# Performance work log

Hardware: AMD Instinct MI355X
Metric: run time of the kernel (lower is better)

The kernel has to match this reference:

```python
"""Hybrid decoder trunk: DEPTH macaron layers, each with parallel gated token mixers.

Per layer l:
  x = x + 0.5 * SwiGLU_1(RMSNorm(x))
  h = RMSNorm(x)
  p = h @ W_in   (one combined projection; columns partitioned among all mixers + branch gates)
  A = sliding-window GQA (window 128, rotary, per-head attention sinks), banded 128-query blocks
  B = multi-scale causal pooling (windows 2/4/8/16 per channel group, mean minus token), per-group linear, per-channel scale
  C = gated linear attention (low-rank data-dependent decay, chunked), per-head RMSNorm, swish output gate
  m = sum_b sigmoid(gate_b(h)) * (branch_b @ W_br_b)      (per-channel gates, one per branch)
  x = x + m @ W_out
  x = x + 0.5 * SwiGLU_2(RMSNorm(x))
out = RMSNorm(x)

Inputs: x (BATCH, SEQ, D_MODEL) float32, positions (BATCH, SEQ) int32, per-layer stacked weights.
Output: (BATCH, SEQ, D_MODEL).
"""
import jax, jax.numpy as jnp
from jax import lax

D_MODEL = 2048
BATCH = 4
SEQ = 2048
DEPTH = 4

ATT_HEADS = 12
ATT_KV_HEADS = 4
HEAD_DIM = 64
WINDOW = 128
ATT_BLOCK = 128
ROPE_THETA = 10000.0
ATT_Q_W = ATT_HEADS * HEAD_DIM
ATT_KV_W = ATT_KV_HEADS * HEAD_DIM
POOL_WINDOWS = (2, 4, 8, 16)
POOL_GROUPS = 4
POOL_GROUP_DIM = 192
POOL_WIDTH = POOL_GROUPS * POOL_GROUP_DIM
GLA_HEADS = 4
GLA_DK = 96
GLA_DV = 192
GLA_QK_W = GLA_HEADS * GLA_DK
GLA_V_W = GLA_HEADS * GLA_DV
GLA_LOWRANK = 16
GLA_TAU = 16.0
GLA_CHUNK = 64
N_BRANCH = 3
D_FF = 5632
EPS = 1e-6
W_IN_COLS = ATT_Q_W + 2 * ATT_KV_W + POOL_WIDTH + 2 * GLA_QK_W + 2 * GLA_V_W + GLA_LOWRANK + N_BRANCH * D_MODEL


def rms_norm(x, g):
    xf = x.astype(jnp.float32)
    y = xf * lax.rsqrt(jnp.mean(xf * xf, axis=-1, keepdims=True) + EPS)
    return (y * g.astype(jnp.float32)).astype(x.dtype)


def swiglu(h, wi, wo):
    a, b = jnp.split(h @ wi, 2, axis=-1)
    return (jax.nn.silu(a) * b) @ wo


def rope(x, positions):
    half = HEAD_DIM // 2
    inv_freq = ROPE_THETA ** (-jnp.arange(half, dtype=jnp.float32) / half)
    ang = positions.astype(jnp.float32)[..., None] * inv_freq
    cos = jnp.cos(ang)[:, :, None, :]
    sin = jnp.sin(ang)[:, :, None, :]
    xf = x.astype(jnp.float32)
    x1, x2 = xf[..., :half], xf[..., half:]
    out = jnp.concatenate([x1 * cos - x2 * sin, x2 * cos + x1 * sin], axis=-1)
    return out.astype(x.dtype)


def sliding_window_sink_attention(q, k, v, sinks):
    B, S, H, Dh = q.shape
    nb = S // ATT_BLOCK
    G = H // ATT_KV_HEADS
    qb = q.reshape(B, nb, ATT_BLOCK, ATT_KV_HEADS, G, Dh)
    kb = k.reshape(B, nb, ATT_BLOCK, ATT_KV_HEADS, Dh)
    vb = v.reshape(B, nb, ATT_BLOCK, ATT_KV_HEADS, Dh)
    pad = ((0, 0), (1, 0), (0, 0), (0, 0), (0, 0))
    kw = jnp.concatenate([jnp.pad(kb, pad)[:, :-1], kb], axis=2)
    vw = jnp.concatenate([jnp.pad(vb, pad)[:, :-1], vb], axis=2)
    s = jnp.einsum('bnqkgd,bnskd->bnkgqs', qb, kw, preferred_element_type=jnp.float32) * (HEAD_DIM ** -0.5)
    qi = jnp.arange(ATT_BLOCK)[:, None]
    si = jnp.arange(2 * ATT_BLOCK)[None, :]
    rel = ATT_BLOCK + qi - si
    band = (rel >= 0) & (rel < WINDOW)
    has_prev = (jnp.arange(nb) > 0)[:, None, None] | (si >= ATT_BLOCK)[None]
    mask = band[None] & has_prev
    s = jnp.where(mask[None, :, None, None], s, -jnp.inf)
    sink = sinks.astype(jnp.float32).reshape(ATT_KV_HEADS, G)[None, None, :, :, None, None]
    sink_col = jnp.broadcast_to(sink, s.shape[:-1] + (1,))
    p = jax.nn.softmax(jnp.concatenate([s, sink_col], axis=-1), axis=-1)[..., :-1]
    o = jnp.einsum('bnkgqs,bnskd->bnqkgd', p.astype(v.dtype), vw)
    return o.reshape(B, S, H * Dh)


def pool_mixer(u, w_pool, pool_scale):
    B, S, _ = u.shape
    uf = u.astype(jnp.float32)
    c = jnp.pad(jnp.cumsum(uf, axis=1), ((0, 0), (1, 0), (0, 0)))
    outs = []
    for gi, w in enumerate(POOL_WINDOWS):
        sl = slice(gi * POOL_GROUP_DIM, (gi + 1) * POOL_GROUP_DIM)
        cg = c[..., sl]
        upper = cg[:, 1:]
        lower = jnp.pad(cg, ((0, 0), (w - 1, 0), (0, 0)))[:, :S]
        cnt = jnp.minimum(jnp.arange(1, S + 1), w).astype(jnp.float32)[None, :, None]
        outs.append((upper - lower) / cnt - uf[..., sl])
    d = jnp.stack(outs, axis=2)
    y = jnp.einsum('bsgc,gcd->bsgd', d, w_pool.astype(jnp.float32)).reshape(B, S, POOL_WIDTH)
    return (y * pool_scale.astype(jnp.float32)).astype(u.dtype)


def gla_chunked(q, k, v, gk):
    B, S, H, dk = q.shape
    dv = v.shape[-1]
    nc = S // GLA_CHUNK

    def to_chunks(a):
        return a.reshape(B, nc, GLA_CHUNK, H, a.shape[-1]).transpose(1, 0, 3, 2, 4)

    q, k, v, gk = to_chunks(q * (GLA_DK ** -0.5)), to_chunks(k), to_chunks(v), to_chunks(gk)
    b = jnp.cumsum(gk, axis=3)
    b_last = b[..., -1:, :]
    q_t = q * jnp.exp(b)
    k_t = k * jnp.exp(-b)
    k_s = k * jnp.exp(b_last - b)
    causal = jnp.tril(jnp.ones((GLA_CHUNK, GLA_CHUNK), dtype=bool))
    a = jnp.where(causal, jnp.einsum('nbhid,nbhjd->nbhij', q_t, k_t), 0.0)
    o_intra = jnp.einsum('nbhij,nbhjv->nbhiv', a, v)

    def step(state, inp):
        qn, kn, vn, decay = inp
        o = jnp.einsum('bhid,bhdv->bhiv', qn, state)
        state = state * decay[:, :, 0, :, None] + jnp.einsum('bhjd,bhjv->bhdv', kn, vn)
        return state, o

    s0 = jnp.zeros((B, H, dk, dv), jnp.float32)
    _, o_inter = lax.scan(step, s0, (q_t, k_s, v, jnp.exp(b_last)))
    o = o_intra + o_inter
    return o.transpose(1, 0, 3, 2, 4).reshape(B, S, H, dv)


def hybrid_mixer(h, positions, w_in, b_gate, att_sinks, w_pool, pool_scale, w_gla_a2, b_gla_a,
                 gla_norm, w_br_att, w_br_pool, w_br_gla, w_out):
    B, S, _ = h.shape
    proj = h @ w_in
    sizes = [ATT_Q_W, ATT_KV_W, ATT_KV_W, POOL_WIDTH, GLA_QK_W, GLA_QK_W, GLA_V_W, GLA_V_W, GLA_LOWRANK]
    points, acc = [], 0
    for sz in sizes:
        acc += sz
        points.append(acc)
    qa, ka, va, pu, qg, kg, vg, og, lr, gate_logits = jnp.split(proj, points, axis=-1)

    qa = rope(qa.reshape(B, S, ATT_HEADS, HEAD_DIM), positions)
    ka = rope(ka.reshape(B, S, ATT_KV_HEADS, HEAD_DIM), positions)
    va = va.reshape(B, S, ATT_KV_HEADS, HEAD_DIM)
    y_att = sliding_window_sink_attention(qa, ka, va, att_sinks)

    y_pool = pool_mixer(pu, w_pool, pool_scale)

    f32 = jnp.float32
    gk = jax.nn.log_sigmoid((lr @ w_gla_a2).astype(f32) + b_gla_a.astype(f32)) / GLA_TAU
    o = gla_chunked(qg.astype(f32).reshape(B, S, GLA_HEADS, GLA_DK),
                    kg.astype(f32).reshape(B, S, GLA_HEADS, GLA_DK),
                    vg.astype(f32).reshape(B, S, GLA_HEADS, GLA_DV),
                    gk.reshape(B, S, GLA_HEADS, GLA_DK))
    o = o * lax.rsqrt(jnp.mean(o * o, axis=-1, keepdims=True) + EPS)
    o = o.reshape(B, S, GLA_V_W) * gla_norm.astype(f32) * jax.nn.silu(og.astype(f32))
    y_gla = o.astype(h.dtype)

    gates = jax.nn.sigmoid(gate_logits.astype(f32) + b_gate.astype(f32)).reshape(B, S, N_BRANCH, D_MODEL)
    merged = (gates[:, :, 0] * (y_att @ w_br_att).astype(f32)
              + gates[:, :, 1] * (y_pool @ w_br_pool).astype(f32)
              + gates[:, :, 2] * (y_gla @ w_br_gla).astype(f32))
    return merged.astype(h.dtype) @ w_out


def setup_inputs(seed: int = 0) -> dict:
    key = jax.random.key(seed)
    ks = jax.random.split(key, 24)
    L, D, F = DEPTH, D_MODEL, D_FF

    def nrm(k, shape, scale):
        return jax.random.normal(k, shape, jnp.float32) * scale

    def gain(k, shape):
        return 1.0 + 0.02 * jax.random.normal(k, shape, jnp.float32)

    offsets = jax.random.randint(ks[1], (BATCH, 1), 0, 4096, dtype=jnp.int32)
    positions = offsets + jnp.arange(SEQ, dtype=jnp.int32)[None, :]
    return {
        "x": jax.random.normal(ks[0], (BATCH, SEQ, D), jnp.float32),
        "positions": positions,
        "norm_ffn1": gain(ks[2], (L, D)),
        "ffn1_wi": nrm(ks[3], (L, D, 2 * F), D ** -0.5),
        "ffn1_wo": nrm(ks[4], (L, F, D), F ** -0.5),
        "norm_mix": gain(ks[5], (L, D)),
        "w_in": nrm(ks[6], (L, D, W_IN_COLS), D ** -0.5),
        "b_gate": nrm(ks[7], (L, N_BRANCH * D), 0.02),
        "att_sinks": nrm(ks[8], (L, ATT_HEADS), 0.5),
        "w_pool": nrm(ks[9], (L, POOL_GROUPS, POOL_GROUP_DIM, POOL_GROUP_DIM), POOL_GROUP_DIM ** -0.5),
        "pool_scale": gain(ks[10], (L, POOL_WIDTH)),
        "w_gla_a2": nrm(ks[11], (L, GLA_LOWRANK, GLA_QK_W), GLA_LOWRANK ** -0.5),
        "b_gla_a": nrm(ks[12], (L, GLA_QK_W), 0.1),
        "gla_norm": gain(ks[13], (L, GLA_V_W)),
        "w_br_att": nrm(ks[14], (L, ATT_Q_W, D), ATT_Q_W ** -0.5),
        "w_br_pool": nrm(ks[15], (L, POOL_WIDTH, D), POOL_WIDTH ** -0.5),
        "w_br_gla": nrm(ks[16], (L, GLA_V_W, D), GLA_V_W ** -0.5),
        "w_out": nrm(ks[17], (L, D, D), D ** -0.5),
        "norm_ffn2": gain(ks[18], (L, D)),
        "ffn2_wi": nrm(ks[19], (L, D, 2 * F), D ** -0.5),
        "ffn2_wo": nrm(ks[20], (L, F, D), F ** -0.5),
        "norm_final": gain(ks[21], (D,)),
    }


def reference(x, positions, norm_ffn1, ffn1_wi, ffn1_wo, norm_mix, w_in, b_gate, att_sinks, w_pool,
              pool_scale, w_gla_a2, b_gla_a, gla_norm, w_br_att, w_br_pool, w_br_gla, w_out,
              norm_ffn2, ffn2_wi, ffn2_wo, norm_final):
    for l in range(DEPTH):
        x = x + 0.5 * swiglu(rms_norm(x, norm_ffn1[l]), ffn1_wi[l], ffn1_wo[l])
        h = rms_norm(x, norm_mix[l])
        x = x + hybrid_mixer(h, positions, w_in[l], b_gate[l], att_sinks[l], w_pool[l], pool_scale[l],
                             w_gla_a2[l], b_gla_a[l], gla_norm[l], w_br_att[l], w_br_pool[l],
                             w_br_gla[l], w_out[l])
        x = x + 0.5 * swiglu(rms_norm(x, norm_ffn2[l]), ffn2_wi[l], ffn2_wo[l])
    return rms_norm(x, norm_final)
```

## Files before the change

### kernel.hip

```cpp
#include <hip/hip_runtime.h>
#include <cstdio>
#include <cstdint>
#include <cmath>
namespace pg8 {
#define PG8_LAS __attribute__((address_space(3)))
typedef unsigned short bf16_t;
typedef short bf16x8 __attribute__((ext_vector_type(8)));
typedef float f32x4 __attribute__((ext_vector_type(4)));
typedef unsigned u32x4 __attribute__((ext_vector_type(4)));
constexpr int BM = 256, BK = 64, HALF = 128, HTB = HALF * BK * 2  , STAGE_BYTES = 8 * HTB, NXCD = 8, WGM = 8;

__host__ __device__ __forceinline__ int lds_byte(int r, int c) { const int st = (r >> 4) * 2 + (c >> 5), rr = r & 15, cc = c & 31, ob = rr * 64 + cc * 2; return st * 1024 + (ob ^ (((ob >> 9) & 1) << 5)); }
__host__ __device__ __forceinline__ void stage_rc(int b, int& R, int& C) { const int st = b / 1024, sb = b % 1024, swz = sb ^ (((sb >> 9) & 1) << 5); R = (st >> 1) * 16 + swz / 64; C = (st & 1) * 32 + (swz % 64) / 2; }
__host__ __device__ __forceinline__ int perm32(int rho) { const int n = rho >> 4, i = rho & 15; return 8 * (i >> 2) + 4 * n + (i & 3); }

__host__ __device__ __forceinline__ size_t blk_off(int r, int c, int C) { return ((size_t)(r >> 6) * (size_t)(C >> 6) + (size_t)(c >> 6)) * 4096 + (size_t)(r & 63) * 64 + (size_t)(c & 63); }
struct Unit { int pm, pn, seg; };
struct Gemm { const bf16_t* A; const bf16_t* Bt; int M, N, K; size_t segA = 0, segB = 0; };

struct StaticOrder {
    int nM, nN, nwg, G, c;
    __host__ __device__ void init(int M, int N, int G_, int c_) { nM = M / BM; nN = N / BM; nwg = nM * nN; G = G_; c = c_; }
    __host__ __device__ bool next(int i, Unit& u) const {
        const long L = (long)i * G + c; if (L >= nwg) return false;
// ... 515 lines not shown
            for (int j = 0; j < 8; ++j) { q1[j] = x1[j] * cc[j] - x2[j] * ss[j]; q2[j] = x2[j] * cc[j] + x1[j] * ss[j]; }
            w1.x = pk2(q1[0], q1[1]); w1.y = pk2(q1[2], q1[3]); w1.z = pk2(q1[4], q1[5]); w1.w = pk2(q1[6], q1[7]);
            w2.x = pk2(q2[0], q2[1]); w2.y = pk2(q2[2], q2[3]); w2.z = pk2(q2[4], q2[5]); w2.w = pk2(q2[6], q2[7]); }
        *(LAS v4u*)(Ks + kk * 72 + 8 * c4) = w1; *(LAS v4u*)(Ks + kk * 72 + 32 + 8 * c4) = w2; }
    for (int idx = tid; idx < 256 * 8; idx += 512) { const int ch = idx >> 8, kk = idx & 255;
        v4u w = (v4u){0u, 0u, 0u, 0u};
        if (kk >= kk0) w = *(const v4u*)(PROJ + (size_t)(tok0 + kk) * NPROJ + C_VA + kvh * 64 + ch * 8);
        LAS bf16* vp = VT + (ch * 8) * 264 + kk;
        vp[0 * 264] = (bf16)(w.x & 0xffffu); vp[1 * 264] = (bf16)(w.x >> 16); vp[2 * 264] = (bf16)(w.y & 0xffffu); vp[3 * 264] = (bf16)(w.y >> 16);
        vp[4 * 264] = (bf16)(w.z & 0xffffu); vp[5 * 264] = (bf16)(w.z >> 16); vp[6 * 264] = (bf16)(w.w & 0xffffu); vp[7 * 264] = (bf16)(w.w >> 16); }
    const int wave = __builtin_amdgcn_readfirstlane(tid >> 6), lane = tid & 63, g = lane >> 4, c = lane & 15;
    v4u qlo, qhi, nlo, nhi; f32x4 qc0, qc1, qs0, qs1, nc0, nc1, ns0, ns1;
#define ATT_LOADQ(LO, HI, C0, C1, S0, S1, ti_) do { const int id_ = 3 * wave + (ti_), hq_ = kvh * 3 + (id_ >> 3); const size_t t_ = (size_t)(b * SEQ + 128 * blk + 16 * (id_ & 7) + c); \
        LO = *(const v4u*)(PROJ + t_ * NPROJ + C_QA + hq_ * 64 + 8 * g); HI = *(const v4u*)(PROJ + t_ * NPROJ + C_QA + hq_ * 64 + 32 + 8 * g); \
        C0 = *(const f32x4*)(COS + t_ * 32 + 8 * g); C1 = *(const f32x4*)(COS + t_ * 32 + 8 * g + 4); S0 = *(const f32x4*)(SIN + t_ * 32 + 8 * g); S1 = *(const f32x4*)(SIN + t_ * 32 + 8 * g + 4); } while (0)
    ATT_LOADQ(qlo, qhi, qc0, qc1, qs0, qs1, 0);
    __syncthreads();
#pragma unroll 1
    for (int ti = 0; ti < 3; ++ti) {
        const int id = 3 * wave + ti, gq = id >> 3, qt = id & 7, hq = kvh * 3 + gq, qi = 16 * qt + c, kb0 = qt >> 1;
        const size_t t = (size_t)(b * SEQ + 128 * blk + qi);
        if (ti + 1 < 3) ATT_LOADQ(nlo, nhi, nc0, nc1, ns0, ns1, ti + 1);
        bf16x8_t qb[2];
        { const float x1[8] = {bflo(qlo.x), bfhi(qlo.x), bflo(qlo.y), bfhi(qlo.y), bflo(qlo.z), bfhi(qlo.z), bflo(qlo.w), bfhi(qlo.w)};
          const float x2[8] = {bflo(qhi.x), bfhi(qhi.x), bflo(qhi.y), bfhi(qhi.y), bflo(qhi.z), bfhi(qhi.z), bflo(qhi.w), bfhi(qhi.w)};
          const float cc[8] = {qc0.x, qc0.y, qc0.z, qc0.w, qc1.x, qc1.y, qc1.z, qc1.w}, ss[8] = {qs0.x, qs0.y, qs0.z, qs0.w, qs1.x, qs1.y, qs1.z, qs1.w};
          float q1[8], q2[8];
#pragma unroll
          for (int j = 0; j < 8; ++j) { q1[j] = (x1[j] * cc[j] - x2[j] * ss[j]) * 0.125f; q2[j] = (x2[j] * cc[j] + x1[j] * ss[j]) * 0.125f; }
          v4u w1, w2; w1.x = pk2(q1[0], q1[1]); w1.y = pk2(q1[2], q1[3]); w1.z = pk2(q1[4], q1[5]); w1.w = pk2(q1[6], q1[7]);
          w2.x = pk2(q2[0], q2[1]); w2.y = pk2(q2[2], q2[3]); w2.z = pk2(q2[4], q2[5]); w2.w = pk2(q2[6], q2[7]);
          qb[0] = __builtin_bit_cast(bf16x8_t, w1); qb[1] = __builtin_bit_cast(bf16x8_t, w2); }
        bf16x8_t kf[10][2];
#pragma unroll
        for (int kt = 0; kt < 10; ++kt)
#pragma unroll
            for (int ks = 0; ks < 2; ++ks) kf[kt][ks] = *(const LAS bf16x8_t*)(Ks + (32 * kb0 + 16 * kt + c) * 72 + 32 * ks + 8 * g);
        __builtin_amdgcn_sched_barrier(0);
        f32x4 st[10];
#pragma unroll
        for (int kt = 0; kt < 10; ++kt) { f32x4 acc = (f32x4){0.f, 0.f, 0.f, 0.f};
#pragma unroll
            for (int ks = 0; ks < 2; ++ks) acc = __builtin_amdgcn_mfma_f32_16x16x32_bf16(kf[kt][ks], qb[ks], acc, 0, 0, 0);
            st[kt] = acc; }
        v2u vlo[5][4], vhi[5][4];
#pragma unroll
        for (int ks = 0; ks < 5; ++ks)
#pragma unroll
            for (int dt = 0; dt < 4; ++dt) { const LAS bf16* vr = VT + (16 * dt + c) * 264 + 32 * (kb0 + ks) + 4 * g; vlo[ks][dt] = *(const LAS v2u*)vr; vhi[ks][dt] = *(const LAS v2u*)(vr + 16); }
        const float sink = sinks[hq];
        float m = sink;
#pragma unroll
        for (int kt = 0; kt < 10; ++kt)
#pragma unroll
            for (int r = 0; r < 4; ++r) { const int kk = 32 * kb0 + 16 * kt + 4 * g + r; const bool ok = (kk >= qi + 1) && (kk <= qi + 128) && (kk >= kk0);
                st[kt][r] = ok ? st[kt][r] : -1e30f; m = fmaxf(m, st[kt][r]); }
        m = fmaxf(m, __shfl_xor(m, 16)); m = fmaxf(m, __shfl_xor(m, 32));
        float l = 0.f;
#pragma unroll
        for (int kt = 0; kt < 10; ++kt)
#pragma unroll
            for (int r = 0; r < 4; ++r) { const float p = (st[kt][r] > -1e29f) ? __expf(st[kt][r] - m) : 0.f; st[kt][r] = p; l += p; }
        l += __shfl_xor(l, 16); l += __shfl_xor(l, 32);
        l += __expf(sink - m);
        f32x4 o[4];
#pragma unroll
        for (int dt = 0; dt < 4; ++dt) o[dt] = (f32x4){0.f, 0.f, 0.f, 0.f};
#pragma unroll
        for (int ks = 0; ks < 5; ++ks) { v4u pw; pw.x = pk2(st[2 * ks][0], st[2 * ks][1]); pw.y = pk2(st[2 * ks][2], st[2 * ks][3]); pw.z = pk2(st[2 * ks + 1][0], st[2 * ks + 1][1]); pw.w = pk2(st[2 * ks + 1][2], st[2 * ks + 1][3]);
            const bf16x8_t pb = __builtin_bit_cast(bf16x8_t, pw);
#pragma unroll
            for (int dt = 0; dt < 4; ++dt) { const v4u aw = (v4u){vlo[ks][dt].x, vlo[ks][dt].y, vhi[ks][dt].x, vhi[ks][dt].y};
                o[dt] = __builtin_amdgcn_mfma_f32_16x16x32_bf16(__builtin_bit_cast(bf16x8_t, aw), pb, o[dt], 0, 0, 0); } }
        const float inv = 1.0f / l;
#pragma unroll
        for (int dt = 0; dt < 4; ++dt) { v2u w; w.x = pk2(o[dt][0] * inv, o[dt][1] * inv); w.y = pk2(o[dt][2] * inv, o[dt][3] * inv);
            *(v2u*)(YA + pg8::blk_off((int)t, hq * 64 + 16 * dt + 4 * g, BRW)) = w; }
        qlo = nlo; qhi = nhi; qc0 = nc0; qc1 = nc1; qs0 = ns0; qs1 = ns1;
    }
#undef ATT_LOADQ
    __syncthreads();
}

__device__ __forceinline__ void pool_unit(LAS unsigned char* lds, const bf16* PROJ, const bf16* WPT, bf16* YP, int u) {
    int tid = threadIdx.x; asm volatile("" : "+v"(tid));
    const int tile = u >> 2, gp = u & 3, w = 2 << gp;
    const int t0 = tile * 64, s0 = t0 & (SEQ - 1);
    LAS float* U = (LAS float*)lds;
    LAS bf16* DA = (LAS bf16*)(U + 79 * 192);
    for (int idx = tid; idx < 79 * 24; idx += 512) { const int rr = idx / 24, cq = idx - rr * 24; const int srel = s0 - 15 + rr;
        v4u w = (v4u){0u, 0u, 0u, 0u}; if (srel >= 0) w = *(const v4u*)(PROJ + (size_t)(t0 - 15 + rr) * NPROJ + C_PU + gp * 192 + cq * 8);
        *(LAS f32x4*)(U + rr * 192 + cq * 8) = (f32x4){bflo(w.x), bfhi(w.x), bflo(w.y), bfhi(w.y)}; *(LAS f32x4*)(U + rr * 192 + cq * 8 + 4) = (f32x4){bflo(w.z), bfhi(w.z), bflo(w.w), bfhi(w.w)}; }
    __syncthreads();
    for (int idx = tid; idx < 8 * 192; idx += 512) { const int run = idx / 192, c = idx - run * 192, tokb = 8 * run;
        int sq = s0 + tokb; int cnt = (sq + 1) < w ? (sq + 1) : w;
        float sum = 0.f; for (int j = 0; j < cnt; ++j) sum += U[(15 + tokb - j) * 192 + c];
        DA[tokb * 200 + c] = (bf16)f2bf(sum / (float)cnt - U[(15 + tokb) * 192 + c]);
#pragma unroll
        for (int i = 1; i < 8; ++i) { const int tok = tokb + i; sq = s0 + tok; const float ut = U[(15 + tok) * 192 + c];
            sum += ut; if (sq >= w) sum -= U[(15 + tok - w) * 192 + c];
            cnt = (sq + 1) < w ? (sq + 1) : w;
            DA[tok * 200 + c] = (bf16)f2bf(sum / (float)cnt - ut); } }
    __syncthreads();
    {
        const int wave = __builtin_amdgcn_readfirstlane(tid >> 6), lane = tid & 63, g = lane >> 4, c = lane & 15, mt = wave & 3, nh = wave >> 2;
        bf16x8_t db[6];
#pragma unroll
        for (int ks = 0; ks < 6; ++ks) db[ks] = *(const LAS bf16x8_t*)(DA + (16 * mt + c) * 200 + 32 * ks + 8 * g);
        const bf16* wbase = WPT + (size_t)gp * 192 * 192;
#pragma unroll 3
        for (int ni = 0; ni < 6; ++ni) { const int nt = 6 * nh + ni;
            f32x4 acc = (f32x4){0.f, 0.f, 0.f, 0.f};
#pragma unroll
            for (int ks = 0; ks < 6; ++ks) { const bf16x8_t a = *(const bf16x8_t*)(wbase + (size_t)(16 * nt + c) * 192 + 32 * ks + 8 * g);
                acc = __builtin_amdgcn_mfma_f32_16x16x32_bf16(a, db[ks], acc, 0, 0, 0); }
            v2u wv; wv.x = pk2(acc[0], acc[1]); wv.y = pk2(acc[2], acc[3]);
            *(v2u*)(YP + pg8::blk_off(t0 + 16 * mt + c, gp * 192 + 16 * nt + 4 * g, BRW)) = wv; }
    }
    __syncthreads();
}

constexpr size_t GP_QT = 0, GP_KST = 12288, GP_A = 24576, GP_VT = 32768, GP_DEC = 57344, GP_ITEM = 57856;
__device__ __forceinline__ void gla_pre_item(LAS unsigned char* lds, const bf16* PROJ, const float* A2, const float* ba, unsigned char* GPRE, int item) {
    int tid = threadIdx.x; asm volatile("" : "+v"(tid));
    const int bh = item >> 5, ch = item & 31, b = bh >> 2, h = bh & 3;
    const size_t tok0 = (size_t)(b * SEQ + ch * 64);
    unsigned char* gp = GPRE + (size_t)item * GP_ITEM;
    LAS float* LRs = (LAS float*)lds;
    LAS float* A2s = LRs + 64 * 16;
    LAS float* Bs = A2s + 16 * 96;
    LAS bf16* QTs = (LAS bf16*)(Bs + 64 * 96);
    LAS bf16* KTs = QTs + 64 * 104;
    LAS bf16* KSTs = KTs + 64 * 104;
    LAS bf16* VTs = KSTs + 96 * 72;
    if (tid < 128) { const int t = tid >> 1, hq = tid & 1; const v4u w = *(const v4u*)(PROJ + (tok0 + t) * NPROJ + C_LR + hq * 8);
        *(LAS f32x4*)(LRs + t * 16 + hq * 8) = (f32x4){bflo(w.x), bfhi(w.x), bflo(w.y), bfhi(w.y)}; *(LAS f32x4*)(LRs + t * 16 + hq * 8 + 4) = (f32x4){bflo(w.z), bfhi(w.z), bflo(w.w), bfhi(w.w)}; }
    for (int idx = tid; idx < 64 * 24; idx += 512) { const int t = idx / 24, cq = idx - t * 24;
        if (cq < 12) *(LAS v4u*)(QTs + t * 104 + cq * 8) = *(const v4u*)(PROJ + (tok0 + t) * NPROJ + C_QG + h * 96 + cq * 8);
        else *(LAS v4u*)(KTs + t * 104 + (cq - 12) * 8) = *(const v4u*)(PROJ + (tok0 + t) * NPROJ + C_KG + h * 96 + (cq - 12) * 8); }
    for (int idx = tid; idx < 16 * 96; idx += 512) { const int r = idx / 96, d = idx - r * 96; A2s[idx] = A2[r * 384 + h * 96 + d]; }
    for (int idx = tid; idx < 64 * 24; idx += 512) { const int t = idx / 24, cq = idx - t * 24;
        const v4u w = *(const v4u*)(PROJ + (tok0 + t) * NPROJ + C_VG + h * 192 + cq * 8);
        LAS bf16* vp = VTs + (cq * 8) * 72 + t;
        vp[0 * 72] = (bf16)(w.x & 0xffffu); vp[1 * 72] = (bf16)(w.x >> 16); vp[2 * 72] = (bf16)(w.y & 0xffffu); vp[3 * 72] = (bf16)(w.y >> 16);
        vp[4 * 72] = (bf16)(w.z & 0xffffu); vp[5 * 72] = (bf16)(w.z >> 16); vp[6 * 72] = (bf16)(w.w & 0xffffu); vp[7 * 72] = (bf16)(w.w >> 16); }
    __syncthreads();
    {
        const int wv = __builtin_amdgcn_readfirstlane(tid >> 6), ln = tid & 63, g = ln >> 4, c = ln & 15;
#pragma unroll
        for (int rep3 = 0; rep3 < 3; ++rep3) { const int id = wv + 8 * rep3, tt = id / 6, dd = id - tt * 6;
            f32x4 z = (f32x4){0.f, 0.f, 0.f, 0.f};
#pragma unroll
            for (int ks = 0; ks < 4; ++ks) z = __builtin_amdgcn_mfma_f32_16x16x4f32(LRs[(16 * tt + c) * 16 + 4 * ks + g], A2s[(4 * ks + g) * 96 + 16 * dd + c], z, 0, 0, 0);
            const float bb = ba[h * 96 + 16 * dd + c];
#pragma unroll
            for (int r = 0; r < 4; ++r) { const float zz = z[r] + bb; const float ls = fminf(zz, 0.f) - __logf(1.0f + __expf(-fabsf(zz)));
                Bs[(16 * tt + 4 * g + r) * 96 + 16 * dd + c] = ls * (1.0f / 16.0f); } }
    }
    __syncthreads();
    if (tid < 96) { float gv[64];
#pragma unroll
        for (int t = 0; t < 64; ++t) gv[t] = Bs[t * 96 + tid];
        float run = 0.f;
#pragma unroll
        for (int t = 0; t < 64; ++t) { run += gv[t]; Bs[t * 96 + tid] = run; } }
    __syncthreads();
    const float qscale = 0.10206207261596575f;
    for (int idx = tid; idx < 64 * 96; idx += 512) { const int t = idx / 96, d = idx - t * 96;
        const float bb = Bs[idx], bl = Bs[63 * 96 + d];
        const float q = bf2f(QTs[t * 104 + d]), k = bf2f(KTs[t * 104 + d]);
        QTs[t * 104 + d] = (bf16)f2bf(q * qscale * __expf(bb)); KTs[t * 104 + d] = (bf16)f2bf(k * __expf(-bb)); KSTs[d * 72 + t] = (bf16)f2bf(k * __expf(bl - bb)); }
    if (tid < 96) ((float*)(gp + GP_DEC))[tid] = __expf(Bs[63 * 96 + tid]);
    __syncthreads();
    for (int idx = tid; idx < 64 * 12; idx += 512) { const int r = idx / 12, cq = idx - r * 12; *(v4u*)(gp + GP_QT + r * 192 + cq * 16) = *(const LAS v4u*)(QTs + r * 104 + cq * 8); }
    for (int idx = tid; idx < 96 * 8; idx += 512) { const int r = idx >> 3, cq = idx & 7; *(v4u*)(gp + GP_KST + r * 128 + cq * 16) = *(const LAS v4u*)(KSTs + r * 72 + cq * 8); }
    for (int idx = tid; idx < 192 * 8; idx += 512) { const int r = idx >> 3, cq = idx & 7; *(v4u*)(gp + GP_VT + r * 128 + cq * 16) = *(const LAS v4u*)(VTs + r * 72 + cq * 8); }
    {
        const int wave = __builtin_amdgcn_readfirstlane(tid >> 6), lane = tid & 63, g = lane >> 4, c = lane & 15;
#pragma unroll
        for (int rep = 0; rep < 2; ++rep) { const int id = wave + 8 * rep, it = id >> 2, jt = id & 3;
            f32x4 acc = (f32x4){0.f, 0.f, 0.f, 0.f};
            if (jt <= it) {
#pragma unroll
                for (int ks = 0; ks < 3; ++ks) { const bf16x8_t a = *(const LAS bf16x8_t*)(KTs + (16 * jt + c) * 104 + 32 * ks + 8 * g), bq = *(const LAS bf16x8_t*)(QTs + (16 * it + c) * 104 + 32 * ks + 8 * g);
                    acc = __builtin_amdgcn_mfma_f32_16x16x32_bf16(a, bq, acc, 0, 0, 0); } }
            const int i = 16 * it + c, j0 = 16 * jt + 4 * g;
            v2u w; w.x = pk2(j0 + 0 <= i ? acc[0] : 0.f, j0 + 1 <= i ? acc[1] : 0.f); w.y = pk2(j0 + 2 <= i ? acc[2] : 0.f, j0 + 3 <= i ? acc[3] : 0.f);
            *(v2u*)(gp + GP_A + i * 128 + j0 * 2) = w; }
    }
    __syncthreads();
}
constexpr int GS_QT = 0, GS_KST = 13312, GS_A = 27136, GS_VT = 36352, GS_DEC = 45568, GS_BUF = 46080;
__device__ __forceinline__ void gla_scan_unit(LAS unsigned char* lds, const unsigned char* GPRE, float* GO, int u) {
    int tid = threadIdx.x; asm volatile("" : "+v"(tid));
    const int bh = u / 3, s3 = u - 3 * bh, b = bh >> 2, h = bh & 3;
    const int wave = __builtin_amdgcn_readfirstlane(tid >> 6), lane = tid & 63, g = lane >> 4, c = lane & 15, th = wave >> 2, jt = wave & 3;
    int goff[5], loff[5];
#pragma unroll
    for (int i = 0; i < 5; ++i) { const int q = tid + 512 * i;
        if (q < 768) { const int r = q / 12, cq = q - r * 12; goff[i] = (int)GP_QT + r * 192 + cq * 16; loff[i] = GS_QT + r * 208 + cq * 16; }
        else if (q < 1536) { const int p = q - 768, r = p >> 3, cq = p & 7; goff[i] = (int)GP_KST + r * 128 + cq * 16; loff[i] = GS_KST + r * 144 + cq * 16; }
        else if (q < 2048) { const int p = q - 1536, r = p >> 3, cq = p & 7; goff[i] = (int)GP_A + r * 128 + cq * 16; loff[i] = GS_A + r * 144 + cq * 16; }
        else { const int p = q - 2048, r = p >> 3, cq = p & 7; goff[i] = (int)GP_VT + (64 * s3 + r) * 128 + cq * 16; loff[i] = GS_VT + r * 144 + cq * 16; } }
    f32x4 S[6];
#pragma unroll
    for (int i = 0; i < 6; ++i) S[i] = (f32x4){0.f, 0.f, 0.f, 0.f};
    v4u rg[5]; v4u rd = (v4u){0u, 0u, 0u, 0u};
    { const unsigned char* gp = GPRE + (size_t)(bh * 32) * GP_ITEM;
#pragma unroll
      for (int i = 0; i < 5; ++i) rg[i] = *(const v4u*)(gp + goff[i]);
      if (tid < 24) rd = *(const v4u*)(gp + GP_DEC + tid * 16);
#pragma unroll
      for (int i = 0; i < 5; ++i) *(LAS v4u*)(lds + loff[i]) = rg[i];
      if (tid < 24) *(LAS v4u*)(lds + GS_DEC + tid * 16) = rd; }
    __syncthreads();
#pragma unroll 1
    for (int ch = 0; ch < 32; ++ch) {
        LAS unsigned char* cur = lds + (ch & 1) * GS_BUF; LAS unsigned char* nxt = lds + ((ch + 1) & 1) * GS_BUF;
        if (ch + 1 < 32) { const unsigned char* gp = GPRE + (size_t)(bh * 32 + ch + 1) * GP_ITEM;
#pragma unroll
            for (int i = 0; i < 5; ++i) rg[i] = *(const v4u*)(gp + goff[i]);
            if (tid < 24) rd = *(const v4u*)(gp + GP_DEC + tid * 16); }
        const size_t tokc = (size_t)(b * SEQ + ch * 64);
        bf16x8_t vb[2];
#pragma unroll
        for (int ks = 0; ks < 2; ++ks) vb[ks] = *(const LAS bf16x8_t*)(cur + GS_VT + (16 * jt + c) * 144 + (32 * ks + 8 * g) * 2);
        bf16x8_t sb[3];
#pragma unroll
        for (int ks = 0; ks < 3; ++ks) { v4u w; w.x = pk2(S[2 * ks][0], S[2 * ks][1]); w.y = pk2(S[2 * ks][2], S[2 * ks][3]); w.z = pk2(S[2 * ks + 1][0], S[2 * ks + 1][1]); w.w = pk2(S[2 * ks + 1][2], S[2 * ks + 1][3]);
            sb[ks] = __builtin_bit_cast(bf16x8_t, w); }
#pragma unroll
        for (int ti = 0; ti < 2; ++ti) { const int it = 2 * th + ti;
            f32x4 acc = (f32x4){0.f, 0.f, 0.f, 0.f};
#pragma unroll
            for (int ks = 0; ks < 2; ++ks) { const bf16x8_t a = *(const LAS bf16x8_t*)(cur + GS_A + (16 * it + c) * 144 + (32 * ks + 8 * g) * 2);
                acc = __builtin_amdgcn_mfma_f32_16x16x32_bf16(a, vb[ks], acc, 0, 0, 0); }
#pragma unroll
            for (int ks = 0; ks < 3; ++ks) { const v2u lo = *(const LAS v2u*)(cur + GS_QT + (16 * it + c) * 208 + (32 * ks + 4 * g) * 2), hi = *(const LAS v2u*)(cur + GS_QT + (16 * it + c) * 208 + (32 * ks + 16 + 4 * g) * 2);
                const v4u w = (v4u){lo.x, lo.y, hi.x, hi.y};
                acc = __builtin_amdgcn_mfma_f32_16x16x32_bf16(__builtin_bit_cast(bf16x8_t, w), sb[ks], acc, 0, 0, 0); }
            float* op = GO + (tokc + 16 * it + 4 * g) * BRW + h * 192 + 64 * s3 + 16 * jt + c;
            op[0 * BRW] = acc[0]; op[1 * BRW] = acc[1]; op[2 * BRW] = acc[2]; op[3 * BRW] = acc[3]; }
#pragma unroll
        for (int i = 0; i < 6; ++i) { const f32x4 d4 = *(const LAS f32x4*)(cur + GS_DEC + (16 * i + 4 * g) * 4);
            S[i] = S[i] * d4;
#pragma unroll
            for (int ks = 0; ks < 2; ++ks) { const bf16x8_t a = *(const LAS bf16x8_t*)(cur + GS_KST + (16 * i + c) * 144 + (32 * ks + 8 * g) * 2);
                S[i] = __builtin_amdgcn_mfma_f32_16x16x32_bf16(a, vb[ks], S[i], 0, 0, 0); } }
        if (ch + 1 < 32) {
#pragma unroll
            for (int i = 0; i < 5; ++i) *(LAS v4u*)(nxt + loff[i]) = rg[i];
            if (tid < 24) *(LAS v4u*)(nxt + GS_DEC + tid * 16) = rd; }
        __syncthreads();
    }
}
__device__ __forceinline__ void gla_norm_phase(const float* GO, const bf16* PROJ, const float* gnorm, bf16* YG, int gw, int NGW, int lane) {
    asm volatile("" : "+v"(lane));
    f32x4 gn[3];
#pragma unroll
    for (int j = 0; j < 3; ++j) gn[j] = *(const f32x4*)(gnorm + 12 * lane + 4 * j);
#pragma unroll 1
    for (int t0 = gw; t0 < NTOK; t0 += 4 * NGW) {
        f32x4 o[4][3]; v2u og[4][3];
#pragma unroll
        for (int q = 0; q < 4; ++q) { const int tq = t0 + q * NGW; const size_t t = (size_t)(tq < NTOK ? tq : t0);
#pragma unroll
            for (int j = 0; j < 3; ++j) { o[q][j] = *(const f32x4*)(GO + t * BRW + 12 * lane + 4 * j); og[q][j] = *(const v2u*)(PROJ + t * NPROJ + C_OG + 12 * lane + 4 * j); } }
#pragma unroll
        for (int q = 0; q < 4; ++q) { const int tq = t0 + q * NGW; if (tq >= NTOK) break; const size_t t = (size_t)tq;
            float ss = 0.f;
#pragma unroll
            for (int j = 0; j < 3; ++j) ss += (o[q][j].x * o[q][j].x + o[q][j].y * o[q][j].y) + (o[q][j].z * o[q][j].z + o[q][j].w * o[q][j].w);
            ss += __shfl_xor(ss, 1); ss += __shfl_xor(ss, 2); ss += __shfl_xor(ss, 4); ss += __shfl_xor(ss, 8);
            const float rstd = 1.0f / sqrtf(ss * (1.0f / 192.0f) + EPS);
#pragma unroll
            for (int j = 0; j < 3; ++j) { const float g0 = bflo(og[q][j].x), g1 = bfhi(og[q][j].x), g2 = bflo(og[q][j].y), g3 = bfhi(og[q][j].y);
                const float y0 = o[q][j].x * rstd * gn[j].x * (g0 / (1.0f + __expf(-g0))), y1 = o[q][j].y * rstd * gn[j].y * (g1 / (1.0f + __expf(-g1)));
                const float y2 = o[q][j].z * rstd * gn[j].z * (g2 / (1.0f + __expf(-g2))), y3 = o[q][j].w * rstd * gn[j].w * (g3 / (1.0f + __expf(-g3)));
                v2u w; w.x = pk2(y0, y1); w.y = pk2(y2, y3);
                *(v2u*)(YG + pg8::blk_off((int)t, 12 * lane + 4 * j, BRW)) = w; } }
    }
}

__global__ void __launch_bounds__(NWAVES * 64, 2) mega_fwd(Args A) {
    extern __shared__ __attribute__((aligned(16))) unsigned char lds_raw[];
    LAS unsigned char* lds = (LAS unsigned char*)lds_raw;
    const int tid = threadIdx.x;
    const int G = gridDim.x, bx = blockIdx.x;
    unsigned char* ws = A.ws;
    for (int u = tid; u < (LDS_BYTES - LDSCTL_OFF) / 4; u += NWAVES * 64) ((LAS unsigned*)(lds + LDSCTL_OFF))[u] = 0u;
    __syncthreads();
    XcdBarrier bar = xcd_barrier_post((unsigned*)(ws + WS_CTL) + CW_BAR, (volatile LAS unsigned*)(lds + MISC_OFF) + 8);

    float* X = (float*)(ws + WS_X); bf16* H = (bf16*)(ws + WS_H); bf16* ACT = (bf16*)(ws + WS_ACT); bf16* PROJ = (bf16*)(ws + WS_PROJ);
    bf16* Y = (bf16*)(ws + WS_Y); float* MACC = (float*)(ws + WS_MACC); bf16* MB = (bf16*)(ws + WS_MB); float* GO = (float*)(ws + WS_GO);
    const float* COS = (const float*)(ws + WS_ROPE); const float* SIN = COS + (size_t)NTOK * 32;

    { int t_ = threadIdx.x; asm volatile("" : "+v"(t_)); const int w_ = __builtin_amdgcn_readfirstlane(t_ >> 6); p0_prologue(A, lds, bx * NWAVES + w_, G * NWAVES, w_, t_ & 63); }
    conv_until(A, lds, TL_WO1, 0);
    xcd_barrier(bar);

#pragma unroll 1
    for (int step = 0; step < 3 * DEPTH; ++step) {
        const int l = step / 3, kind = step - 3 * l;
        unsigned char* wl = ws + WS_W + (size_t)l * LW_END;
        const unsigned long long* ssq = (const unsigned long long*)(ws + WS_CTL + CTL_SSQ) + (size_t)step * NTOK; unsigned long long* ssq_next = (unsigned long long*)(ws + WS_CTL + CTL_SSQ) + (size_t)(step + 1) * NTOK;
        if (kind != 1) {
            { pg8::Gemm g{H, (const bf16*)(wl + (kind == 0 ? LW_WI1 : LW_WI2)), NTOK, NWI, DM}; pg8::StaticOrder S; S.init(NTOK, NWI, G, bx);
              pg8::EpiSwiglu E{ACT, DFF, ssq};
              pg8::gemm_phase<pg8::EpiSwiglu, pg8::StaticOrder, true, true>(lds + RING_OFF, g, S, E); }
            { const int rem1 = ((NTOK / 256) * (NWI / 256)) % G;
              conv_until(A, lds, l * TL_LAYER + (kind == 0 ? TL_WIN : TL_LAYER), (rem1 != 0 && bx >= rem1) ? 3 : 0); }
            xcd_barrier(bar);
        } else {
            const int nunits = (NTOK / 256) * (NPROJ / 256), nfull = nunits / G, rem = nunits - nfull * G;
#pragma unroll 1
            for (int part = 0; part < 2; ++part) {
                pg8::Gemm g{H, (const bf16*)(wl + LW_WIN), NTOK, NPROJ, DM}; pg8::RangeOrder S; S.init(NTOK, NPROJ, G, bx); S.i0 = part ? nfull : 0; S.n = part ? 1 : nfull;
                pg8::EpiProj E{PROJ, NPROJ, (const float*)A.in[7] + (size_t)l * 6144, GATE_TILE0, ssq};
                pg8::gemm_phase<pg8::EpiProj, pg8::RangeOrder, true, true>(lds + RING_OFF, g, S, E);
                if (part == 0) xcd_barrier(bar);
            }
            if (bx >= rem) { const int mb = bx - rem, ms = G - rem;
                for (int u = mb; u < 512; u += ms) pool_unit(lds, PROJ, (const bf16*)(ws + WS_WPT) + (size_t)l * 4 * 192 * 192, Y + (size_t)NTOK * BRW, u);
                for (int it = mb; it < 512; it += ms) gla_pre_item(lds, PROJ, (const float*)A.in[11] + (size_t)l * 16 * 384, (const float*)A.in[12] + l * 384, ws + WS_GPRE, it); }
            xcd_barrier(bar);
            if (G > 96) { if (bx < 48) gla_scan_unit(lds, ws + WS_GPRE, GO, bx);
                          else for (int u = bx - 48; u < 256; u += G - 48) att_unit(lds, PROJ, COS, SIN, (const float*)A.in[8] + l * 12, Y, u); }
            else { for (int u = bx; u < 48; u += G) gla_scan_unit(lds, ws + WS_GPRE, GO, u);
                   for (int u = bx; u < 256; u += G) att_unit(lds, PROJ, COS, SIN, (const float*)A.in[8] + l * 12, Y, u); }
            conv_until(A, lds, l * TL_LAYER + TL_WI2, (G > 96 && bx >= 48) ? 2 : 0);
            xcd_barrier(bar);
            { int t_ = threadIdx.x; asm volatile("" : "+v"(t_)); gla_norm_phase(GO, PROJ, (const float*)A.in[13] + l * 768, Y + (size_t)2 * NTOK * BRW, bx * NWAVES + __builtin_amdgcn_readfirstlane(t_ >> 6), G * NWAVES, t_ & 63); }
            xcd_barrier(bar);
            { pg8::Gemm g{Y, (const bf16*)(wl + LW_WBR), NTOK, DM, BRW, (size_t)NTOK * BRW * 2, (size_t)DM * BRW * 2}; pg8::SegOrder S; S.init(NTOK, DM, G, bx); S.nseg = 3;
              pg8::EpiMergeSeg E{PROJ + C_GATE, NPROJ, DM, MB, DM};
              pg8::gemm_phase<pg8::EpiMergeSeg, pg8::SegOrder, true, true>(lds + RING_OFF, g, S, E); }
            xcd_barrier(bar);
        }
        { const bf16* Ap = (kind == 1) ? (const bf16*)MB : (const bf16*)ACT; const int Kd = (kind == 1) ? DM : DFF;
          const bf16* Bp = (const bf16*)(wl + (kind == 0 ? LW_WO1 : (kind == 1 ? LW_WOUT : LW_WO2)));
          pg8::Gemm g{Ap, Bp, NTOK, DM, Kd}; pg8::StaticOrder S; S.init(NTOK, DM, G, bx);
          pg8::EpiResid E{H, ssq_next, DM, kind == 1 ? 1.0f : 0.5f};
          pg8::gemm_phase<pg8::EpiResid, pg8::StaticOrder, true, true>(lds + RING_OFF, g, S, E); }
        conv_until(A, lds, l * TL_LAYER + (kind == 0 ? TL_BRA : (kind == 1 ? TL_WO2 : TL_LAYER + TL_WO1)), 0);
        xcd_barrier(bar);
    }
    { int t_ = threadIdx.x; asm volatile("" : "+v"(t_)); final_phase(H, (const unsigned long long*)(ws + WS_CTL + CTL_SSQ) + (size_t)12 * NTOK, (const float*)A.in[21], A.out, bx * NWAVES + __builtin_amdgcn_readfirstlane(t_ >> 6), G * NWAVES, t_ & 63); }
}

extern "C" void kernel_launch(void* const* d_in, const int* in_sizes, int n_in, void* d_out, int out_size, void* d_ws, size_t ws_size, hipStream_t stream) {
    static int grid = 0;
    if (grid == 0) {
        if (n_in != 22 || in_sizes[0] != NTOK * DM || out_size != NTOK * DM || ws_size < WS_END) {
            fprintf(stderr, "kernel_launch: unexpected shapes (n_in %d, in0 %d, out %d, ws %zu < %zu); nothing launched\n", n_in, n_in > 0 ? in_sizes[0] : -1, out_size, ws_size, (size_t)WS_END); grid = -1; return; }
        int dev = 0, cus = 0, per_cu = 0;
        if (hipGetDevice(&dev) != hipSuccess || hipDeviceGetAttribute(&cus, hipDeviceAttributeMultiprocessorCount, dev) != hipSuccess) { grid = -1; return; }
        if (hipFuncSetAttribute((const void*)mega_fwd, hipFuncAttributeMaxDynamicSharedMemorySize, LDS_BYTES) != hipSuccess) { fprintf(stderr, "kernel_launch: hipFuncSetAttribute failed\n"); grid = -1; return; }
        if (hipOccupancyMaxActiveBlocksPerMultiprocessor(&per_cu, (const void*)mega_fwd, NWAVES * 64, LDS_BYTES) != hipSuccess || per_cu < 1) { fprintf(stderr, "kernel_launch: occupancy query says %d\n", per_cu); (void)hipGetLastError(); grid = -1; return; }
        grid = cus;
    }
    if (grid < 0) return;
    if (hipMemsetAsync((char*)d_ws + WS_CTL, 0, CTL_ZERO_BYTES, stream) != hipSuccess) return;
    Args a{};
    for (int i = 0; i < 22; ++i) a.in[i] = d_in[i];
    a.out = (float*)d_out; a.ws = (unsigned char*)d_ws;
    hipLaunchKernelGGL(mega_fwd, dim3(grid), dim3(NWAVES * 64), LDS_BYTES, stream, a);
}
```

Measured before the change: 6.607 ms.

## Cache pool weights in registers and prefetch next GLA pre-item loads

The pooling phase now loops over units inside one call and keeps the per-group 192x192 weight fragments in registers. This applies when the stride keeps the same channel group, and it avoids reloading weights from global memory for every unit. The GLA preprocessing loop software-pipelines its global loads: the next item's projection, low-rank and A2 values are fetched into registers while the current item is computed. This adds large register footprints (36 bf16x8 fragments plus the prefetch buffers), which may reduce occupancy or cause spills.

```diff
diff --git a/kernel.hip b/kernel.hip
--- a/kernel.hip
+++ b/kernel.hip
@@ -621,50 +621,56 @@
     __syncthreads();
 }
 
-__device__ __forceinline__ void pool_unit(LAS unsigned char* lds, const bf16* PROJ, const bf16* WPT, bf16* YP, int u) {
+__device__ __forceinline__ void pool_units(LAS unsigned char* lds, const bf16* PROJ, const bf16* WPT, bf16* YP, int first, int stride, int nunits) {
     int tid = threadIdx.x; asm volatile("" : "+v"(tid));
-    const int tile = u >> 2, gp = u & 3, w = 2 << gp;
-    const int t0 = tile * 64, s0 = t0 & (SEQ - 1);
+    if (first >= nunits) return;
+    const int gp = first & 3, w = 2 << gp;
+    const int wave = __builtin_amdgcn_readfirstlane(tid >> 6), lane = tid & 63, g = lane >> 4, c = lane & 15, mt = wave & 3, nh = wave >> 2;
     LAS float* U = (LAS float*)lds;
     LAS bf16* DA = (LAS bf16*)(U + 79 * 192);
-    for (int idx = tid; idx < 79 * 24; idx += 512) { const int rr = idx / 24, cq = idx - rr * 24; const int srel = s0 - 15 + rr;
-        v4u w = (v4u){0u, 0u, 0u, 0u}; if (srel >= 0) w = *(const v4u*)(PROJ + (size_t)(t0 - 15 + rr) * NPROJ + C_PU + gp * 192 + cq * 8);
-        *(LAS f32x4*)(U + rr * 192 + cq * 8) = (f32x4){bflo(w.x), bfhi(w.x), bflo(w.y), bfhi(w.y)}; *(LAS f32x4*)(U + rr * 192 + cq * 8 + 4) = (f32x4){bflo(w.z), bfhi(w.z), bflo(w.w), bfhi(w.w)}; }
-    __syncthreads();
-    for (int idx = tid; idx < 8 * 192; idx += 512) { const int run = idx / 192, c = idx - run * 192, tokb = 8 * run;
-        int sq = s0 + tokb; int cnt = (sq + 1) < w ? (sq + 1) : w;
-        float sum = 0.f; for (int j = 0; j < cnt; ++j) sum += U[(15 + tokb - j) * 192 + c];
-        DA[tokb * 200 + c] = (bf16)f2bf(sum / (float)cnt - U[(15 + tokb) * 192 + c]);
-#pragma unroll
-        for (int i = 1; i < 8; ++i) { const int tok = tokb + i; sq = s0 + tok; const float ut = U[(15 + tok) * 192 + c];
-            sum += ut; if (sq >= w) sum -= U[(15 + tok - w) * 192 + c];
-            cnt = (sq + 1) < w ? (sq + 1) : w;
-            DA[tok * 200 + c] = (bf16)f2bf(sum / (float)cnt - ut); } }
-    __syncthreads();
-    {
-        const int wave = __builtin_amdgcn_readfirstlane(tid >> 6), lane = tid & 63, g = lane >> 4, c = lane & 15, mt = wave & 3, nh = wave >> 2;
-        bf16x8_t db[6];
-#pragma unroll
-        for (int ks = 0; ks < 6; ++ks) db[ks] = *(const LAS bf16x8_t*)(DA + (16 * mt + c) * 200 + 32 * ks + 8 * g);
-        const bf16* wbase = WPT + (size_t)gp * 192 * 192;
-#pragma unroll 3
-        for (int ni = 0; ni < 6; ++ni) { const int nt = 6 * nh + ni;
-            f32x4 acc = (f32x4){0.f, 0.f, 0.f, 0.f};
-#pragma unroll
-            for (int ks = 0; ks < 6; ++ks) { const bf16x8_t a = *(const bf16x8_t*)(wbase + (size_t)(16 * nt + c) * 192 + 32 * ks + 8 * g);
-                acc = __builtin_amdgcn_mfma_f32_16x16x32_bf16(a, db[ks], acc, 0, 0, 0); }
-            v2u wv; wv.x = pk2(acc[0], acc[1]); wv.y = pk2(acc[2], acc[3]);
-            *(v2u*)(YP + pg8::blk_off(t0 + 16 * mt + c, gp * 192 + 16 * nt + 4 * g, BRW)) = wv; }
-    }
-    __syncthreads();
+    bf16x8_t wf[6][6];
+    { const bf16* wbase = WPT + (size_t)gp * 192 * 192;
+#pragma unroll
+      for (int ni = 0; ni < 6; ++ni)
+#pragma unroll
+          for (int ks = 0; ks < 6; ++ks) wf[ni][ks] = *(const bf16x8_t*)(wbase + (size_t)(16 * (6 * nh + ni) + c) * 192 + 32 * ks + 8 * g); }
+#pragma unroll 1
+    for (int u = first; u < nunits; u += stride) {
+        const int tile = u >> 2, t0 = tile * 64, s0 = t0 & (SEQ - 1);
+        for (int idx = tid; idx < 79 * 24; idx += 512) { const int rr = idx / 24, cq = idx - rr * 24; const int srel = s0 - 15 + rr;
+            v4u x = (v4u){0u, 0u, 0u, 0u}; if (srel >= 0) x = *(const v4u*)(PROJ + (size_t)(t0 - 15 + rr) * NPROJ + C_PU + gp * 192 + cq * 8);
+            *(LAS f32x4*)(U + rr * 192 + cq * 8) = (f32x4){bflo(x.x), bfhi(x.x), bflo(x.y), bfhi(x.y)}; *(LAS f32x4*)(U + rr * 192 + cq * 8 + 4) = (f32x4){bflo(x.z), bfhi(x.z), bflo(x.w), bfhi(x.w)}; }
+        __syncthreads();
+        for (int idx = tid; idx < 8 * 192; idx += 512) { const int run = idx / 192, cc = idx - run * 192, tokb = 8 * run;
+            int sq = s0 + tokb; int cnt = (sq + 1) < w ? (sq + 1) : w;
+            float sum = 0.f; for (int j = 0; j < cnt; ++j) sum += U[(15 + tokb - j) * 192 + cc];
+            DA[tokb * 200 + cc] = (bf16)f2bf(sum / (float)cnt - U[(15 + tokb) * 192 + cc]);
+#pragma unroll
+            for (int i = 1; i < 8; ++i) { const int tok = tokb + i; sq = s0 + tok; const float ut = U[(15 + tok) * 192 + cc];
+                sum += ut; if (sq >= w) sum -= U[(15 + tok - w) * 192 + cc];
+                cnt = (sq + 1) < w ? (sq + 1) : w;
+                DA[tok * 200 + cc] = (bf16)f2bf(sum / (float)cnt - ut); } }
+        __syncthreads();
+        {
+            bf16x8_t db[6];
+#pragma unroll
+            for (int ks = 0; ks < 6; ++ks) db[ks] = *(const LAS bf16x8_t*)(DA + (16 * mt + c) * 200 + 32 * ks + 8 * g);
+#pragma unroll
+            for (int ni = 0; ni < 6; ++ni) { const int nt = 6 * nh + ni;
+                f32x4 acc = (f32x4){0.f, 0.f, 0.f, 0.f};
+#pragma unroll
+                for (int ks = 0; ks < 6; ++ks) acc = __builtin_amdgcn_mfma_f32_16x16x32_bf16(wf[ni][ks], db[ks], acc, 0, 0, 0);
+                v2u wv; wv.x = pk2(acc[0], acc[1]); wv.y = pk2(acc[2], acc[3]);
+                *(v2u*)(YP + pg8::blk_off(t0 + 16 * mt + c, gp * 192 + 16 * nt + 4 * g, BRW)) = wv; }
+        }
+        __syncthreads();
+    }
 }
 
 constexpr size_t GP_QT = 0, GP_KST = 12288, GP_A = 24576, GP_VT = 32768, GP_DEC = 57344, GP_ITEM = 57856;
-__device__ __forceinline__ void gla_pre_item(LAS unsigned char* lds, const bf16* PROJ, const float* A2, const float* ba, unsigned char* GPRE, int item) {
+__device__ __forceinline__ void gla_pre_items(LAS unsigned char* lds, const bf16* PROJ, const float* A2, const float* ba, unsigned char* GPRE, int first, int stride, int nitems) {
     int tid = threadIdx.x; asm volatile("" : "+v"(tid));
-    const int bh = item >> 5, ch = item & 31, b = bh >> 2, h = bh & 3;
-    const size_t tok0 = (size_t)(b * SEQ + ch * 64);
-    unsigned char* gp = GPRE + (size_t)item * GP_ITEM;
+    if (first >= nitems) return;
     LAS float* LRs = (LAS float*)lds;
     LAS float* A2s = LRs + 64 * 16;
     LAS float* Bs = A2s + 16 * 96;
@@ -672,17 +678,28 @@
     LAS bf16* KTs = QTs + 64 * 104;
     LAS bf16* KSTs = KTs + 64 * 104;
     LAS bf16* VTs = KSTs + 96 * 72;
-    if (tid < 128) { const int t = tid >> 1, hq = tid & 1; const v4u w = *(const v4u*)(PROJ + (tok0 + t) * NPROJ + C_LR + hq * 8);
+    v4u rlr = (v4u){0u, 0u, 0u, 0u}, rqk[3], rv[3]; float ra2[3];
+#define PRE_LOAD(it_) do { const int bh_ = (it_) >> 5, h_ = bh_ & 3; const size_t tk_ = (size_t)((bh_ >> 2) * SEQ + ((it_) & 31) * 64); \
+        if (tid < 128) rlr = *(const v4u*)(PROJ + (tk_ + (tid >> 1)) * NPROJ + C_LR + (tid & 1) * 8); \
+        _Pragma("unroll") for (int i_ = 0; i_ < 3; ++i_) { const int idx_ = tid + 512 * i_, t_ = idx_ / 24, cq_ = idx_ - t_ * 24; \
+            rqk[i_] = *(const v4u*)(PROJ + (tk_ + t_) * NPROJ + (cq_ < 12 ? C_QG + h_ * 96 + cq_ * 8 : C_KG + h_ * 96 + (cq_ - 12) * 8)); \
+            rv[i_] = *(const v4u*)(PROJ + (tk_ + t_) * NPROJ + C_VG + h_ * 192 + cq_ * 8); \
+            const int r_ = idx_ / 96, d_ = idx_ - r_ * 96; ra2[i_] = A2[r_ * 384 + h_ * 96 + d_]; } } while (0)
+    PRE_LOAD(first);
+#pragma unroll 1
+    for (int item = first; item < nitems; item += stride) {
+    const int bh = item >> 5, ch = item & 31, b = bh >> 2, h = bh & 3;
+    unsigned char* gp = GPRE + (size_t)item * GP_ITEM;
+    if (tid < 128) { const int t = tid >> 1, hq = tid & 1; const v4u w = rlr;
         *(LAS f32x4*)(LRs + t * 16 + hq * 8) = (f32x4){bflo(w.x), bfhi(w.x), bflo(w.y), bfhi(w.y)}; *(LAS f32x4*)(LRs + t * 16 + hq * 8 + 4) = (f32x4){bflo(w.z), bfhi(w.z), bflo(w.w), bfhi(w.w)}; }
-    for (int idx = tid; idx < 64 * 24; idx += 512) { const int t = idx / 24, cq = idx - t * 24;
-        if (cq < 12) *(LAS v4u*)(QTs + t * 104 + cq * 8) = *(const v4u*)(PROJ + (tok0 + t) * NPROJ + C_QG + h * 96 + cq * 8);
-        else *(LAS v4u*)(KTs + t * 104 + (cq - 12) * 8) = *(const v4u*)(PROJ + (tok0 + t) * NPROJ + C_KG + h * 96 + (cq - 12) * 8); }
-    for (int idx = tid; idx < 16 * 96; idx += 512) { const int r = idx / 96, d = idx - r * 96; A2s[idx] = A2[r * 384 + h * 96 + d]; }
-    for (int idx = tid; idx < 64 * 24; idx += 512) { const int t = idx / 24, cq = idx - t * 24;
-        const v4u w = *(const v4u*)(PROJ + (tok0 + t) * NPROJ + C_VG + h * 192 + cq * 8);
-        LAS bf16* vp = VTs + (cq * 8) * 72 + t;
+#pragma unroll
+    for (int i = 0; i < 3; ++i) { const int idx = tid + 512 * i, t = idx / 24, cq = idx - t * 24;
+        if (cq < 12) *(LAS v4u*)(QTs + t * 104 + cq * 8) = rqk[i]; else *(LAS v4u*)(KTs + t * 104 + (cq - 12) * 8) = rqk[i];
+        A2s[idx] = ra2[i];
+        const v4u w = rv[i]; LAS bf16* vp = VTs + (cq * 8) * 72 + t;
         vp[0 * 72] = (bf16)(w.x & 0xffffu); vp[1 * 72] = (bf16)(w.x >> 16); vp[2 * 72] = (bf16)(w.y & 0xffffu); vp[3 * 72] = (bf16)(w.y >> 16);
         vp[4 * 72] = (bf16)(w.z & 0xffffu); vp[5 * 72] = (bf16)(w.z >> 16); vp[6 * 72] = (bf16)(w.w & 0xffffu); vp[7 * 72] = (bf16)(w.w >> 16); }
+    if (item + stride < nitems) PRE_LOAD(item + stride);
     __syncthreads();
     {
         const int wv = __builtin_amdgcn_readfirstlane(tid >> 6), ln = tid & 63, g = ln >> 4, c = ln & 15;
@@ -728,6 +745,8 @@
             *(v2u*)(gp + GP_A + i * 128 + j0 * 2) = w; }
     }
     __syncthreads();
+    }
+#undef PRE_LOAD
 }
 constexpr int GS_QT = 0, GS_KST = 13312, GS_A = 27136, GS_VT = 36352, GS_DEC = 45568, GS_BUF = 46080;
 __device__ __forceinline__ void gla_scan_unit(LAS unsigned char* lds, const unsigned char* GPRE, float* GO, int u) {
@@ -861,8 +880,9 @@
                 if (part == 0) xcd_barrier(bar);
             }
             if (bx >= rem) { const int mb = bx - rem, ms = G - rem;
-                for (int u = mb; u < 512; u += ms) pool_unit(lds, PROJ, (const bf16*)(ws + WS_WPT) + (size_t)l * 4 * 192 * 192, Y + (size_t)NTOK * BRW, u);
-                for (int it = mb; it < 512; it += ms) gla_pre_item(lds, PROJ, (const float*)A.in[11] + (size_t)l * 16 * 384, (const float*)A.in[12] + l * 384, ws + WS_GPRE, it); }
+                if ((ms & 3) == 0) pool_units(lds, PROJ, (const bf16*)(ws + WS_WPT) + (size_t)l * 4 * 192 * 192, Y + (size_t)NTOK * BRW, mb, ms, 512);
+                else for (int u = mb; u < 512; u += ms) pool_units(lds, PROJ, (const bf16*)(ws + WS_WPT) + (size_t)l * 4 * 192 * 192, Y + (size_t)NTOK * BRW, u, 512, 512);
+                gla_pre_items(lds, PROJ, (const float*)A.in[11] + (size_t)l * 16 * 384, (const float*)A.in[12] + l * 384, ws + WS_GPRE, mb, ms, 512); }
             xcd_barrier(bar);
             if (G > 96) { if (bx < 48) gla_scan_unit(lds, ws + WS_GPRE, GO, bx);
                           else for (int u = bx - 48; u < 256; u += G - 48) att_unit(lds, PROJ, COS, SIN, (const float*)A.in[8] + l * 12, Y, u); }
```

After: 6.567 ms. No clear change (-0.6%).
